# Performance work log

Measured on AMD Instinct MI355X. Metric: run time of the kernel, lower is better.

## Reference

```python
"""Hybrid decoder block (parallel head groups, Hymba-style integration).

One residual layer over all SEQ positions, causal throughout:
  1. x += W_out( concat[ retention heads | stick-breaking heads ] )( RMSNorm(x) )
     A single combined input projection produces the columns of both head groups.
     - retention group (RetNet): rotary q/k, multi-scale per-head exponential decay,
       chunkwise-recurrent form (parallel inside 128-token chunks, recurrent state
       across chunks), per-head RMS group norm, swish output gate.
     - stick-breaking group: QK-norm, beta = sigmoid(q.k/sqrt(d)), weight
       beta[t,s] * prod_{s<j<t}(1-beta[t,j]) in log space, strictly causal,
       swept in 128-query blocks, no positional encoding.
  2. x += cross-attention (4 heads, QK-norm, softmax) into 256 memory tokens.
  3. x += squared-ReLU MLP (hidden 4*D_MODEL).
Inputs:  x (BATCH, SEQ, D_MODEL) f32, mem (BATCH, 256, D_MODEL) f32,
         positions (BATCH, SEQ) int32, per-layer weights stacked on a DEPTH axis.
Output:  (BATCH, SEQ, D_MODEL).
"""
import jax, jax.numpy as jnp
from jax import lax

D_MODEL = 1024
BATCH = 4
SEQ = 4096
DEPTH = 1

MEM_LEN = 256
RET_WIDTH = D_MODEL // 2
RET_HEADS = 4
RET_DK = RET_WIDTH // RET_HEADS
RET_DV = RET_WIDTH // RET_HEADS
SB_WIDTH = D_MODEL - RET_WIDTH
SB_HEADS = 8
SB_DH = SB_WIDTH // SB_HEADS
MIX_WIDTH = RET_WIDTH + SB_WIDTH
IN_COLS = 4 * RET_WIDTH + 3 * SB_WIDTH
X_HEADS = 4
X_DH = D_MODEL // X_HEADS
D_FF = 4 * D_MODEL
CHUNK = 128
Q_BLOCK = 128
ROPE_BASE = 10000.0
EPS = 1e-6


def rms_norm(t, gain):
    tf = t.astype(jnp.float32)
    return tf * lax.rsqrt(jnp.mean(tf * tf, axis=-1, keepdims=True) + EPS) * gain.astype(jnp.float32)


def split_heads(t, n_heads):
    b, s, _ = t.shape
    return t.reshape(b, s, n_heads, -1).transpose(0, 2, 1, 3)


def merge_heads(t):
    b, h, s, d = t.shape
    return t.transpose(0, 2, 1, 3).reshape(b, s, h * d)


def rotary(t, positions):
    d = t.shape[-1]
    inv_freq = ROPE_BASE ** (-jnp.arange(0, d, 2, dtype=jnp.float32) / d)
    ang = positions.astype(jnp.float32)[:, None, :, None] * inv_freq
    cos, sin = jnp.cos(ang), jnp.sin(ang)
    tf = t.astype(jnp.float32)
    t1, t2 = tf[..., : d // 2], tf[..., d // 2:]
    return jnp.concatenate([t1 * cos - t2 * sin, t2 * cos + t1 * sin], axis=-1)


def chunkwise_retention(q, k, v):
    b, h, s, dk = q.shape
    dv = v.shape[-1]
    n_chunks = s // CHUNK
    log_gamma = jnp.log1p(-(2.0 ** (-5.0 - jnp.arange(h, dtype=jnp.float32))))
    idx = jnp.arange(CHUNK, dtype=jnp.float32)
    rel = idx[:, None] - idx[None, :]
    causal = rel >= 0
    decay_in = jnp.where(causal, jnp.exp(log_gamma[:, None, None] * jnp.where(causal, rel, 0.0)), 0.0)
    q_decay = jnp.exp(log_gamma[:, None] * (idx + 1.0))
    k_decay = jnp.exp(log_gamma[:, None] * (CHUNK - 1.0 - idx))
    chunk_decay = jnp.exp(log_gamma * CHUNK)

    def to_chunks(t):
        return t.astype(jnp.float32).reshape(b, h, n_chunks, CHUNK, -1).transpose(2, 0, 1, 3, 4)

    qc, kc, vc = to_chunks(q), to_chunks(k), to_chunks(v)

    def step(state, inp):
        qi, ki, vi = inp
        scores = jnp.einsum('bhqd,bhkd->bhqk', qi, ki) * decay_in
        out = (jnp.einsum('bhqk,bhkv->bhqv', scores, vi)
               + jnp.einsum('bhqd,bhdv->bhqv', qi * q_decay[None, :, :, None], state))
        state = (state * chunk_decay[None, :, None, None]
                 + jnp.einsum('bhkd,bhkv->bhdv', ki * k_decay[None, :, :, None], vi))
        return state, out

    state0 = jnp.zeros((b, h, dk, dv), jnp.float32)
    _, out = lax.scan(step, state0, (qc, kc, vc))
    return out.transpose(1, 2, 0, 3, 4).reshape(b, h, s, dv)


def stick_breaking_attention(q, k, v):
    b, h, s, d = q.shape
    scale = d ** -0.5
    n_blocks = s // Q_BLOCK
    qb = q.astype(jnp.float32).reshape(b, h, n_blocks, Q_BLOCK, d).transpose(2, 0, 1, 3, 4)
    kf = k.astype(jnp.float32)
    vf = v.astype(jnp.float32)
    kpos = jnp.arange(s)

    def block(args):
        qi, start = args
        z = jnp.einsum('bhqd,bhkd->bhqk', qi, kf) * scale
        qpos = start + jnp.arange(Q_BLOCK)
        mask = kpos[None, :] < qpos[:, None]
        log_beta = jax.nn.log_sigmoid(z)
        log_one_minus = jnp.where(mask, jax.nn.log_sigmoid(-z), 0.0)
        tail = lax.cumsum(log_one_minus, axis=3, reverse=True) - log_one_minus
        w = jnp.where(mask, jnp.exp(log_beta + tail), 0.0)
        return jnp.einsum('bhqk,bhkd->bhqd', w, vf)

    starts = jnp.arange(n_blocks, dtype=jnp.int32) * Q_BLOCK
    out = lax.map(block, (qb, starts))
    return out.transpose(1, 2, 0, 3, 4).reshape(b, h, s, d)


def setup_inputs(seed: int = 0) -> dict:
    key = jax.random.key(seed)
    ks = jax.random.split(key, 20)

    def w(k, shape, fan_in):
        return jax.random.normal(k, shape, jnp.float32) * (fan_in ** -0.5)

    def gain(k, shape):
        return 1.0 + 0.02 * jax.random.normal(k, shape, jnp.float32)

    x = jax.random.normal(ks[0], (BATCH, SEQ, D_MODEL), jnp.float32)
    mem = jax.random.normal(ks[1], (BATCH, MEM_LEN, D_MODEL), jnp.float32)
    offset = jax.random.randint(ks[2], (BATCH,), 0, 1024, dtype=jnp.int32)
    positions = (offset[:, None] + jnp.arange(SEQ, dtype=jnp.int32)[None, :]).astype(jnp.int32)
    return {
        "x": x,
        "mem": mem,
        "positions": positions,
        "g_mix": gain(ks[3], (DEPTH, D_MODEL)),
        "w_in": w(ks[4], (DEPTH, D_MODEL, IN_COLS), D_MODEL),
        "ret_gn_g": gain(ks[5], (DEPTH, RET_HEADS, RET_DV)),
        "sb_q_g": gain(ks[6], (DEPTH, SB_HEADS, SB_DH)),
        "sb_k_g": gain(ks[7], (DEPTH, SB_HEADS, SB_DH)),
        "w_out": w(ks[8], (DEPTH, MIX_WIDTH, D_MODEL), MIX_WIDTH),
        "g_xattn": gain(ks[9], (DEPTH, D_MODEL)),
        "g_mem": gain(ks[10], (DEPTH, D_MODEL)),
        "w_xq": w(ks[11], (DEPTH, D_MODEL, D_MODEL), D_MODEL),
        "w_xkv": w(ks[12], (DEPTH, D_MODEL, 2 * D_MODEL), D_MODEL),
        "xq_g": gain(ks[13], (DEPTH, X_HEADS, X_DH)),
        "xk_g": gain(ks[14], (DEPTH, X_HEADS, X_DH)),
        "w_xo": w(ks[15], (DEPTH, D_MODEL, D_MODEL), D_MODEL),
        "g_mlp": gain(ks[16], (DEPTH, D_MODEL)),
        "w_up": w(ks[17], (DEPTH, D_MODEL, D_FF), D_MODEL),
        "w_down": w(ks[18], (DEPTH, D_FF, D_MODEL), D_FF),
    }


def reference(x, mem, positions, g_mix, w_in, ret_gn_g, sb_q_g, sb_k_g, w_out,
              g_xattn, g_mem, w_xq, w_xkv, xq_g, xk_g, w_xo, g_mlp, w_up, w_down):
    R, S = RET_WIDTH, SB_WIDTH
    for layer in range(DEPTH):
        h = rms_norm(x, g_mix[layer])
        proj = h @ w_in[layer].astype(jnp.float32)
        rq, rk, rv, rg, sq, sk, sv = jnp.split(
            proj, [R, 2 * R, 3 * R, 4 * R, 4 * R + S, 4 * R + 2 * S], axis=-1)

        rq = rotary(split_heads(rq, RET_HEADS), positions)
        rk = rotary(split_heads(rk, RET_HEADS), positions) * (RET_DK ** -0.5)
        ro = chunkwise_retention(rq, rk, split_heads(rv, RET_HEADS))
        ro = rms_norm(ro, ret_gn_g[layer][None, :, None, :])
        ro = merge_heads(ro) * jax.nn.silu(rg)

        sq = rms_norm(split_heads(sq, SB_HEADS), sb_q_g[layer][None, :, None, :])
        sk = rms_norm(split_heads(sk, SB_HEADS), sb_k_g[layer][None, :, None, :])
        so = merge_heads(stick_breaking_attention(sq, sk, split_heads(sv, SB_HEADS)))

        mix = jnp.concatenate([ro, so], axis=-1)
        x = x + (mix @ w_out[layer].astype(jnp.float32)).astype(x.dtype)

        hx = rms_norm(x, g_xattn[layer])
        m = rms_norm(mem, g_mem[layer])
        xq = rms_norm(split_heads(hx @ w_xq[layer].astype(jnp.float32), X_HEADS),
                      xq_g[layer][None, :, None, :])
        xk, xv = jnp.split(m @ w_xkv[layer].astype(jnp.float32), 2, axis=-1)
        xk = rms_norm(split_heads(xk, X_HEADS), xk_g[layer][None, :, None, :])
        xv = split_heads(xv, X_HEADS)
        scores = jnp.einsum('bhqd,bhkd->bhqk', xq, xk) * (X_DH ** -0.5)
        probs = jax.nn.softmax(scores, axis=-1)
        xo = merge_heads(jnp.einsum('bhqk,bhkd->bhqd', probs, xv))
        x = x + (xo @ w_xo[layer].astype(jnp.float32)).astype(x.dtype)

        hm = rms_norm(x, g_mlp[layer])
        up = jnp.square(jax.nn.relu(hm @ w_up[layer].astype(jnp.float32)))
        x = x + (up @ w_down[layer].astype(jnp.float32)).astype(x.dtype)
    return x
```

## Files before the change

kernel.hip:

```cpp
#include <hip/hip_runtime.h>
#include <stdint.h>
#include <cstdio>

#define LAS __attribute__((address_space(3)))
#define GAS __attribute__((address_space(1)))
typedef unsigned short bf16;
typedef short bf16x8 __attribute__((ext_vector_type(8)));
typedef float f32x4 __attribute__((ext_vector_type(4)));
typedef unsigned u32x4 __attribute__((ext_vector_type(4)));
typedef unsigned u32x2 __attribute__((ext_vector_type(2)));
typedef GAS unsigned gu32;

#ifndef MK_N_LAUNCHES
#define MK_N_LAUNCHES 1
#endif
constexpr int NPHASE = 11;
#ifndef PROBE_MASK
#define PROBE_MASK 0
#endif
constexpr int NWAVES = 8, NTHR = 512;

constexpr int BATCH = 4, SEQ = 4096, DM = 1024, M = BATCH * SEQ;
constexpr int NIN = 3584, FF = 4096, MEML = 256, MROWS = BATCH * MEML;
constexpr int NPROJ = 2560, P_RQ = 0, P_RK = 512, P_RG = 1024, P_SQ = 1536, P_SK = 2048;
// ... 332 lines not shown
#pragma unroll
        for (int ai = 0; ai < 2; ++ai)
#pragma unroll
            for (int m = 0; m < 4; ++m) {
                const int gr = u.pm * 256 + ai * 128 + wr * 64 + m * 16 + fr, b = gr >> 12, sq = gr & (SEQ - 1);
                const float s = rinv1[gr];
                f32x4 a[2][2];
#pragma unroll
                for (int bj = 0; bj < 2; ++bj) { a[bj][0] = acc[ai][bj][m][0] * s; a[bj][1] = acc[ai][bj][m][1] * s; }
                if (seg <= 1) {
                    const int g = 4 * wc + fq;
                    const f32x4* c4 = (const f32x4*)(cs + (size_t)gr * 64 + 4 * g);
                    const f32x4 c01 = c4[0], c23 = c4[1];
                    const f32x4 cosv = (f32x4){c01[0], c01[2], c23[0], c23[2]}, sinv = (f32x4){c01[1], c01[3], c23[1], c23[3]};
                    const float eidx = (float)((gr & 127) + 1);
#pragma unroll
                    for (int bj = 0; bj < 2; ++bj) {
                        const int h = 2 * half + bj;
                        const float e = eidx * lg2gamma(h);
                        const float sc = (seg == 0) ? __builtin_amdgcn_exp2f(e) : 0.08838834764831845f * __builtin_amdgcn_exp2f(-e);
                        const f32x4 x = a[bj][0], y = a[bj][1];
                        const f32x4 o1 = (x * cosv - y * sinv) * sc, o2 = (y * cosv + x * sinv) * sc;
                        const u32x4 w = pack8u(o1, o2);
                        *(u32x4*)(proj + (size_t)gr * NPROJ + (seg == 0 ? P_RQ : P_RK) + h * 128 + 8 * g) = w;
                        if (seg == 1) store_T8(T, (size_t)b * NT + TC_RK + h * 128 + 8 * g, sq, w);
                    }
                } else if (seg == 4 || seg == 5) {
                    float ss = 0.f;
#pragma unroll
                    for (int bj = 0; bj < 2; ++bj)
#pragma unroll
                        for (int n = 0; n < 2; ++n) { const f32x4 t = a[bj][n] * a[bj][n]; ss += (t[0] + t[1]) + (t[2] + t[3]); }
                    ss += __shfl_xor(ss, 16); ss += __shfl_xor(ss, 32);
                    const float inv = rsqrtf(ss * (1.f / 64.f) + EPS);
                    const int head = 4 * half + wc;
                    const float* gp = (seg == 4 ? sb_q_g : sb_k_g) + head * 64 + 8 * fq;
#pragma unroll
                    for (int bj = 0; bj < 2; ++bj) {
                        const f32x4 g0 = *(const f32x4*)(gp + 32 * bj), g1 = *(const f32x4*)(gp + 32 * bj + 4);
                        const u32x4 w = pack8u(a[bj][0] * g0 * inv, a[bj][1] * g1 * inv);
                        *(u32x4*)(proj + (size_t)gr * NPROJ + (seg == 4 ? P_SQ : P_SK) + head * 64 + 32 * bj + 8 * fq) = w;
                    }
                } else if (seg == 3) {
#pragma unroll
                    for (int bj = 0; bj < 2; ++bj) *(u32x4*)(proj + (size_t)gr * NPROJ + P_RG + half * 256 + 128 * bj + 32 * wc + 8 * fq) = pack8u(a[bj][0], a[bj][1]);
                } else {
                    const int chb = (seg == 2 ? TC_RV : TC_SV) + half * 256 + 32 * wc + 8 * fq;
#pragma unroll
                    for (int bj = 0; bj < 2; ++bj) store_T8(T, (size_t)b * NT + chb + 128 * bj, sq, pack8u(a[bj][0], a[bj][1]));
                }
            }
    }
};
struct EpiResid {
    static constexpr bool PERM = true, AFTER_DRAIN = false;
    const float* resid; float* out; bf16* xb; float* ssq;
    __device__ __forceinline__ void operator()(const f32x4 (&acc)[2][2][4][2], const pg8::Unit& u, int wr, int wc, int fr, int fq) const {
#pragma unroll
        for (int ai = 0; ai < 2; ++ai)
#pragma unroll
            for (int m = 0; m < 4; ++m) {
                const int gr = u.pm * 256 + ai * 128 + wr * 64 + m * 16 + fr;
                float ss = 0.f;
#pragma unroll
                for (int bj = 0; bj < 2; ++bj) {
                    const size_t o = (size_t)gr * DM + u.pn * 256 + 128 * bj + 32 * wc + 8 * fq;
                    const f32x4 v0 = acc[ai][bj][m][0] + *(const f32x4*)(resid + o), v1 = acc[ai][bj][m][1] + *(const f32x4*)(resid + o + 4);
                    *(f32x4*)(out + o) = v0; *(f32x4*)(out + o + 4) = v1;
                    *(u32x4*)(xb + o) = pack8u(v0, v1);
                    const f32x4 t = v0 * v0 + v1 * v1; ss += (t[0] + t[1]) + (t[2] + t[3]);
                }
                ss += __shfl_xor(ss, 16); ss += __shfl_xor(ss, 32);
                if (fq == 0) ssq[(size_t)gr * 16 + u.pn * 4 + wc] = ss;
            }
    }
};
struct EpiXQ {
    static constexpr bool PERM = true, AFTER_DRAIN = false;
    bf16* xq; const float* ssq2; float* ssqq;
    __device__ __forceinline__ void operator()(const f32x4 (&acc)[2][2][4][2], const pg8::Unit& u, int wr, int wc, int fr, int fq) const {
#pragma unroll
        for (int ai = 0; ai < 2; ++ai)
#pragma unroll
            for (int m = 0; m < 4; ++m) {
                const int gr = u.pm * 256 + ai * 128 + wr * 64 + m * 16 + fr;
                const float rinv = rsqrtf(sum16(ssq2 + (size_t)gr * 16) * (1.f / DM) + EPS);
                float ss = 0.f;
#pragma unroll
                for (int bj = 0; bj < 2; ++bj) {
                    const f32x4 v0 = acc[ai][bj][m][0] * rinv, v1 = acc[ai][bj][m][1] * rinv;
                    *(u32x4*)(xq + (size_t)gr * DM + u.pn * 256 + 128 * bj + 32 * wc + 8 * fq) = pack8u(v0, v1);
                    const f32x4 t = v0 * v0 + v1 * v1; ss += (t[0] + t[1]) + (t[2] + t[3]);
                }
                ss += __shfl_xor(ss, 16); ss += __shfl_xor(ss, 32);
                if (fq == 0) ssqq[(size_t)gr * 16 + u.pn * 4 + wc] = ss;
            }
    }
};
struct EpiUp {
    static constexpr bool PERM = true, AFTER_DRAIN = false;
    bf16* hid; const float* ssq3;
    __device__ __forceinline__ void operator()(const f32x4 (&acc)[2][2][4][2], const pg8::Unit& u, int wr, int wc, int fr, int fq) const {
#pragma unroll
        for (int ai = 0; ai < 2; ++ai)
#pragma unroll
            for (int m = 0; m < 4; ++m) {
                const int gr = u.pm * 256 + ai * 128 + wr * 64 + m * 16 + fr;
                const float rinv = rsqrtf(sum16(ssq3 + (size_t)gr * 16) * (1.f / DM) + EPS);
#pragma unroll
                for (int bj = 0; bj < 2; ++bj) {
                    f32x4 v0 = acc[ai][bj][m][0] * rinv, v1 = acc[ai][bj][m][1] * rinv;
#pragma unroll
                    for (int e = 0; e < 4; ++e) { const float t0 = fmaxf(v0[e], 0.f), t1 = fmaxf(v1[e], 0.f); v0[e] = t0 * t0; v1[e] = t1 * t1; }
                    *(u32x4*)(hid + (size_t)gr * FF + u.pn * 256 + 128 * bj + 32 * wc + 8 * fq) = pack8u(v0, v1);
                }
            }
    }
};
struct EpiDown {
    static constexpr bool PERM = true, AFTER_DRAIN = false;
    float* out;
    __device__ __forceinline__ void operator()(const f32x4 (&acc)[2][2][4][2], const pg8::Unit& u, int wr, int wc, int fr, int fq) const {
#pragma unroll
        for (int ai = 0; ai < 2; ++ai)
#pragma unroll
            for (int m = 0; m < 4; ++m) {
                const int gr = u.pm * 256 + ai * 128 + wr * 64 + m * 16 + fr;
#pragma unroll
                for (int bj = 0; bj < 2; ++bj) {
                    const size_t o = (size_t)gr * DM + u.pn * 256 + 128 * bj + 32 * wc + 8 * fq;
                    const f32x4 r0 = *(const f32x4*)(out + o), r1 = *(const f32x4*)(out + o + 4);
                    *(f32x4*)(out + o) = acc[ai][bj][m][0] + r0; *(f32x4*)(out + o + 4) = acc[ai][bj][m][1] + r1;
                }
            }
    }
};
template <class Epi>
__device__ __forceinline__ void gemm_big(const Frame& F, const bf16* A, const bf16* Bt, int N, int K, const Epi& E) {
    pg8::Gemm g{A, Bt, M, N, K}; pg8::StaticOrder S; S.init(M, N, F.G, F.bid);
    pg8::gemm_phase<Epi, pg8::StaticOrder, true, true>(F.lds, g, S, E);
}

constexpr int LDA_S = 72, LDC_S = 260;
template <class Epi>
__device__ void gemm_phase_v1(const Frame& F, const bf16* A, const bf16* Bt, int Mr, int N, int K, const Epi& E) {
    const int tid = F.tid, lane = F.lane, wave = F.wave;
    const int wr = wave >> 2, wc = wave & 3;
    const int nN = N / 256, nU = (Mr / 128) * nN, nk = K / 64;
    LAS bf16* As = (LAS bf16*)F.lds;
    LAS bf16* Bs = (LAS bf16*)(F.lds + 128 * LDA_S * 2);
    LAS float* Cs = (LAS float*)F.lds;
    const int lr = tid >> 3, lc = (tid & 7) * 8;
    for (int u = F.bid; u < nU; u += F.G) {
        const int pm = u / nN, pn = u % nN;
        const bf16* Ag = A + (size_t)(pm * 128 + lr) * K + lc;
        const bf16* Bg = Bt + (size_t)(pn * 256 + lr) * K + lc;
        f32x4 acc[4][4];
#pragma unroll
        for (int i = 0; i < 4; ++i)
#pragma unroll
            for (int j = 0; j < 4; ++j) acc[i][j] = (f32x4){0.f, 0.f, 0.f, 0.f};
        u32x4 ra[2], rb[4];
#pragma unroll
        for (int i = 0; i < 2; ++i) ra[i] = *(const u32x4*)(Ag + (size_t)(64 * i) * K);
#pragma unroll
        for (int i = 0; i < 4; ++i) rb[i] = *(const u32x4*)(Bg + (size_t)(64 * i) * K);
        for (int kt = 0; kt < nk; ++kt) {
            __syncthreads();
#pragma unroll
            for (int i = 0; i < 2; ++i) *(LAS u32x4*)(As + (lr + 64 * i) * LDA_S + lc) = ra[i];
#pragma unroll
            for (int i = 0; i < 4; ++i) *(LAS u32x4*)(Bs + (lr + 64 * i) * LDA_S + lc) = rb[i];
            __syncthreads();
            if (kt + 1 < nk) {
#pragma unroll
                for (int i = 0; i < 2; ++i) ra[i] = *(const u32x4*)(Ag + (size_t)(64 * i) * K + (kt + 1) * 64);
#pragma unroll
                for (int i = 0; i < 4; ++i) rb[i] = *(const u32x4*)(Bg + (size_t)(64 * i) * K + (kt + 1) * 64);
            }
#pragma unroll
            for (int kk = 0; kk < 2; ++kk) {
                bf16x8 a[4], b[4];
#pragma unroll
                for (int i = 0; i < 4; ++i) a[i] = *(LAS bf16x8*)(As + (wr * 64 + i * 16 + (lane & 15)) * LDA_S + kk * 32 + (lane >> 4) * 8);
// ... 12 lines not shown
            for (int j = 0; j < 4; ++j)
#pragma unroll
                for (int r = 0; r < 4; ++r) Cs[(wr * 64 + i * 16 + (lane >> 4) * 4 + r) * LDC_S + wc * 64 + j * 16 + (lane & 15)] = acc[i][j][r];
        __syncthreads();
        const bool tr = E.transposed(pn);
        for (int rr = 0; rr < 16; ++rr) {
            const int row = wave * 16 + rr;
            f32x4 v = *(LAS f32x4*)(Cs + row * LDC_S + lane * 4);
            v = E(v, pm * 128 + row, pn, lane);
            if (tr) *(LAS f32x4*)(Cs + row * LDC_S + lane * 4) = v;
        }
        if (tr) { __syncthreads(); E.store_T(Cs, pm, pn, tid); }
    }
    __syncthreads();
}

struct EpiMemKV {
    bf16* memk; bf16* memvT; const float* rinvm; const float* xk_g;
    __device__ __forceinline__ bool transposed(int pn) const { return pn >= 4; }
    __device__ __forceinline__ void store_T(LAS float* Cs, int pm, int pn, int tid) const {
#pragma unroll
        for (int it = 0; it < 8; ++it) {
            const int item = it * NTHR + tid, rg = item & 15, col = item >> 4;
            float f[8];
#pragma unroll
            for (int i = 0; i < 8; ++i) f[i] = Cs[(rg * 8 + i) * LDC_S + col];
            u32x4 o; o[0] = pk2(f[0], f[1]); o[1] = pk2(f[2], f[3]); o[2] = pk2(f[4], f[5]); o[3] = pk2(f[6], f[7]);
            const int row0 = pm * 128 + rg * 8, b = row0 / MEML, key = row0 % MEML;
            *(u32x4*)(memvT + ((size_t)(b * 4 + pn - 4) * 256 + col) * MEML + key) = o;
        }
    }
    __device__ __forceinline__ f32x4 operator()(f32x4 v, int gr, int pn, int lane) const {
        v = v * rinvm[gr];
        if (pn < 4) {
            float ss = wave_sum(v[0] * v[0] + v[1] * v[1] + v[2] * v[2] + v[3] * v[3]);
            const float inv = rsqrtf(ss * (1.f / 256.f) + EPS);
            const float* g = xk_g + pn * 256 + 4 * lane;
            v[0] *= inv * g[0]; v[1] *= inv * g[1]; v[2] *= inv * g[2]; v[3] *= inv * g[3];
            u32x2 o; o[0] = pk2(v[0], v[1]); o[1] = pk2(v[2], v[3]);
            *(u32x2*)(memk + (size_t)gr * DM + pn * 256 + 4 * lane) = o;
        }
        return v;
    }
};

typedef float f32x16 __attribute__((ext_vector_type(16)));
#define MFMA32(a, b, c) __builtin_amdgcn_mfma_f32_32x32x16_bf16((a), (b), (c), 0, 0, 0)
__device__ __forceinline__ bf16x8 pack8(float a0, float a1, float a2, float a3, float a4, float a5, float a6, float a7) {
    u32x4 p; p[0] = pk2(a0, a1); p[1] = pk2(a2, a3); p[2] = pk2(a4, a5); p[3] = pk2(a6, a7);
    return __builtin_bit_cast(bf16x8, p);
}
__device__ void sb_mfma(const Frame& F, const bf16* proj, const bf16* T, bf16* mix) {
    const int lane = F.lane, r = lane & 31, hh = lane >> 5;
    const int gw = F.bid * NWAVES + F.wave, GW = F.G * NWAVES;
    const float c1 = 0.18033688011112042f;
    for (int u = gw; u < BATCH * 8 * 128; u += GW) {
        const int qb = 127 - (u & 127), hd = (u >> 7) & 7, b = u >> 10;
        const int q0 = qb * 32;
        const float gq = wave_max(fabsf(F.sb_q_g[hd * 64 + lane])), gk = wave_max(fabsf(F.sb_k_g[hd * 64 + lane]));
        const float thresh = 152.f + c1 * 64.f * gq * gk * 1.02f;
        bf16x8 qf[4];
        {
            const bf16* qp = proj + ((size_t)b * SEQ + q0 + r) * NPROJ + P_SQ + hd * 64 + 8 * hh;
#pragma unroll
            for (int s = 0; s < 4; ++s) qf[s] = *(const bf16x8*)(qp + 16 * s);
        }
        f32x16 o0, o1;
#pragma unroll
        for (int i = 0; i < 16; ++i) { o0[i] = 0.f; o1[i] = 0.f; }
        float carry = 0.f;
        const bf16* vbase = T + ((size_t)b * NT + TC_SV + hd * 64 + r) * SEQ + 4 * hh;
        for (int k0 = q0; k0 >= 0; k0 -= 32) {
            bf16x8 kf[4];
            {
                const bf16* kp = proj + ((size_t)b * SEQ + k0 + r) * NPROJ + P_SK + hd * 64 + 8 * hh;
#pragma unroll
                for (int s = 0; s < 4; ++s) kf[s] = *(const bf16x8*)(kp + 16 * s);
            }
            u32x2 vl[2][2][2];
#pragma unroll
            for (int n = 0; n < 2; ++n)
#pragma unroll
                for (int ks = 0; ks < 2; ++ks) {
                    const bf16* vp = vbase + (size_t)(32 * n) * SEQ + k0 + 16 * ks;
                    vl[n][ks][0] = *(const u32x2*)(vp); vl[n][ks][1] = *(const u32x2*)(vp + 8);
                }
            f32x16 x;
#pragma unroll
            for (int i = 0; i < 16; ++i) x[i] = 0.f;
#pragma unroll
            for (int s = 0; s < 4; ++s) x = MFMA32(kf[s], qf[s], x);
            const bool diag = (k0 == q0);
            f32x16 tt, ll;
#pragma unroll
            for (int i = 0; i < 16; ++i) {
                const int key = (i & 3) + 8 * (i >> 2) + 4 * hh;
                const bool valid = !diag || (key < r);
                const float t = x[i] * c1;
                const float l = __builtin_amdgcn_logf(1.f + __builtin_amdgcn_exp2f(t));
                tt[i] = valid ? t : -1e30f; ll[i] = valid ? l : 0.f;
            }
            float gt[4], pt[4];
#pragma unroll
            for (int g = 0; g < 4; ++g) {
                ll[4 * g + 2] += ll[4 * g + 3]; ll[4 * g + 1] += ll[4 * g + 2]; ll[4 * g] += ll[4 * g + 1];
                gt[g] = ll[4 * g]; pt[g] = __shfl_xor(gt[g], 32);
            }
            const float T0 = gt[0] + pt[0], T1 = gt[1] + pt[1], T2 = gt[2] + pt[2], T3 = gt[3] + pt[3];
            const float R2 = T3, R1 = R2 + T2, R0 = R1 + T1;
            float bs[4];
            bs[0] = carry + R0 + (hh == 0 ? pt[0] : 0.f); bs[1] = carry + R1 + (hh == 0 ? pt[1] : 0.f);
            bs[2] = carry + R2 + (hh == 0 ? pt[2] : 0.f); bs[3] = carry + (hh == 0 ? pt[3] : 0.f);
            carry += R0 + T0;
#pragma unroll
            for (int i = 0; i < 16; ++i) x[i] = __builtin_amdgcn_exp2f(tt[i] - (bs[i >> 2] + ll[i]));
#pragma unroll
            for (int ks = 0; ks < 2; ++ks) {
                const bf16x8 pf = pack8(x[8 * ks], x[8 * ks + 1], x[8 * ks + 2], x[8 * ks + 3], x[8 * ks + 4], x[8 * ks + 5], x[8 * ks + 6], x[8 * ks + 7]);
                u32x4 v0; v0[0] = vl[0][ks][0][0]; v0[1] = vl[0][ks][0][1]; v0[2] = vl[0][ks][1][0]; v0[3] = vl[0][ks][1][1];
                u32x4 v1; v1[0] = vl[1][ks][0][0]; v1[1] = vl[1][ks][0][1]; v1[2] = vl[1][ks][1][0]; v1[3] = vl[1][ks][1][1];
                o0 = MFMA32(pf, __builtin_bit_cast(bf16x8, v0), o0);
                o1 = MFMA32(pf, __builtin_bit_cast(bf16x8, v1), o1);
            }
            if (__all(carry > thresh)) break;
        }
        bf16* op = mix + ((size_t)b * SEQ + q0 + 4 * hh) * DM + 512 + hd * 64 + r;
#pragma unroll
        for (int i = 0; i < 16; ++i) {
            const int qr = (i & 3) + 8 * (i >> 2);
            op[(size_t)qr * DM] = (bf16)f2bf(o0[i]);
            op[(size_t)qr * DM + 32] = (bf16)f2bf(o1[i]);
        }
    }
}
__device__ void ret_kv(const Frame& F, const bf16* T, float* KVs) {
    const int lane = F.lane, r = lane & 31, hh = lane >> 5, mt = F.wave >> 1, nt0 = (F.wave & 1) * 2;
    for (int u = F.bid; u < BATCH * 4 * 32; u += F.G) {
        const int c = u & 31, h = (u >> 5) & 3, b = u >> 7, s0 = c * 128;
        const bf16* vp = T + ((size_t)b * NT + TC_RV + h * 128 + 32 * mt + r) * SEQ + s0 + 8 * hh;
        const bf16* kp0 = T + ((size_t)b * NT + TC_RK + h * 128 + 32 * nt0 + r) * SEQ + s0 + 8 * hh;
        const bf16* kp1 = kp0 + (size_t)32 * SEQ;
        f32x16 a0, a1;
#pragma unroll
        for (int i = 0; i < 16; ++i) { a0[i] = 0.f; a1[i] = 0.f; }
#pragma unroll
        for (int ks = 0; ks < 8; ++ks) {
            const bf16x8 vf = *(const bf16x8*)(vp + 16 * ks), k0f = *(const bf16x8*)(kp0 + 16 * ks), k1f = *(const bf16x8*)(kp1 + 16 * ks);
            a0 = MFMA32(vf, k0f, a0); a1 = MFMA32(vf, k1f, a1);
        }
        const float g128 = __builtin_amdgcn_exp2f(128.f * lg2gamma(h));
        float* op = KVs + (size_t)u * 16384 + (size_t)(32 * mt + 4 * hh) * 128 + 32 * nt0 + r;
#pragma unroll
        for (int i = 0; i < 16; ++i) { const int row = (i & 3) + 8 * (i >> 2); op[row * 128] = a0[i] * g128; op[row * 128 + 32] = a1[i] * g128; }
    }
}
__device__ void ret_scan(const Frame& F, float* KVs, int wb, int nwb) {
    for (int it = (F.bid - wb) * NTHR + F.tid; it < 16 * 4096; it += nwb * NTHR) {
        const int bh = it >> 12, e4 = (it & 4095) * 4;
        const float g128 = __builtin_amdgcn_exp2f(128.f * lg2gamma(bh & 3));
        float* p = KVs + (size_t)bh * 32 * 16384 + e4;
        f32x4 st = (f32x4){0.f, 0.f, 0.f, 0.f};
#pragma unroll 1
        for (int cb = 0; cb < 4; ++cb) {
            f32x4 t[8];
#pragma unroll
            for (int c = 0; c < 8; ++c) t[c] = *(const f32x4*)(p + (size_t)(cb * 8 + c) * 16384);
#pragma unroll
            for (int c = 0; c < 8; ++c) { *(f32x4*)(p + (size_t)(cb * 8 + c) * 16384) = st; st = st * g128 + t[c]; }
        }
    }
}
__device__ void ret_out(const Frame& F, const bf16* proj, const bf16* T, const float* KVs, bf16* mix) {
    const int lane = F.lane, r = lane & 31, hh = lane >> 5;
    const int gw = F.bid * NWAVES + F.wave, GW = F.G * NWAVES;
    for (int wu = gw; wu < BATCH * 4 * 32 * 4; wu += GW) {
        const int u = wu >> 2, wq = wu & 3, c = u & 31, h = (u >> 5) & 3, b = u >> 7;
        const int q0 = c * 128 + 32 * wq;
        bf16x8 qf[8];
        {
            const bf16* qp = proj + ((size_t)b * SEQ + q0 + r) * NPROJ + P_RQ + h * 128 + 8 * hh;
#pragma unroll
            for (int s = 0; s < 8; ++s) qf[s] = *(const bf16x8*)(qp + 16 * s);
        }
        f32x16 o[4];
#pragma unroll
        for (int n = 0; n < 4; ++n)
#pragma unroll
            for (int i = 0; i < 16; ++i) o[n][i] = 0.f;
        {
            const float* sp = KVs + (size_t)u * 16384 + (size_t)r * 128 + 8 * hh;
#pragma unroll
            for (int n = 0; n < 4; ++n)
#pragma unroll
                for (int ks = 0; ks < 8; ++ks) {
                    const f32x4 lo = *(const f32x4*)(sp + n * 32 * 128 + 16 * ks), hi = *(const f32x4*)(sp + n * 32 * 128 + 16 * ks + 4);
                    o[n] = MFMA32(qf[ks], pack8(lo[0], lo[1], lo[2], lo[3], hi[0], hi[1], hi[2], hi[3]), o[n]);
                }
        }
        for (int kt = 0; kt <= wq; ++kt) {
            const int k0 = c * 128 + 32 * kt;
            f32x16 x;
#pragma unroll
            for (int i = 0; i < 16; ++i) x[i] = 0.f;
            {
                const bf16* kp = proj + ((size_t)b * SEQ + k0 + r) * NPROJ + P_RK + h * 128 + 8 * hh;
#pragma unroll
                for (int s = 0; s < 8; ++s) x = MFMA32(*(const bf16x8*)(kp + 16 * s), qf[s], x);
            }
            if (kt == wq) {
#pragma unroll
                for (int i = 0; i < 16; ++i) { const int key = (i & 3) + 8 * (i >> 2) + 4 * hh; x[i] = (key <= r) ? x[i] : 0.f; }
            }
#pragma unroll
            for (int ks = 0; ks < 2; ++ks) {
                const bf16x8 pf = pack8(x[8 * ks], x[8 * ks + 1], x[8 * ks + 2], x[8 * ks + 3], x[8 * ks + 4], x[8 * ks + 5], x[8 * ks + 6], x[8 * ks + 7]);
#pragma unroll
                for (int n = 0; n < 4; ++n) {
                    const bf16* vp = T + ((size_t)b * NT + TC_RV + h * 128 + 32 * n + r) * SEQ + k0 + 16 * ks + 4 * hh;
                    const u32x2 lo = *(const u32x2*)(vp), hi = *(const u32x2*)(vp + 8);
                    u32x4 vv; vv[0] = lo[0]; vv[1] = lo[1]; vv[2] = hi[0]; vv[3] = hi[1];
                    o[n] = MFMA32(pf, __builtin_bit_cast(bf16x8, vv), o[n]);
                }
            }
        }
#pragma unroll
        for (int i = 0; i < 16; ++i) {
            float ss = o[0][i] * o[0][i] + o[1][i] * o[1][i] + o[2][i] * o[2][i] + o[3][i] * o[3][i];
            ss += __shfl_xor(ss, 1); ss += __shfl_xor(ss, 2); ss += __shfl_xor(ss, 4); ss += __shfl_xor(ss, 8); ss += __shfl_xor(ss, 16);
            const float inv = rsqrtf(ss * (1.f / 128.f) + EPS);
            const size_t row = (size_t)b * SEQ + q0 + (i & 3) + 8 * (i >> 2) + 4 * hh;
#pragma unroll
            for (int n = 0; n < 4; ++n) {
                const int dv = h * 128 + 32 * n + r;
                const float g = bf2f(proj[row * NPROJ + P_RG + dv]);
                const float val = o[n][i] * inv * F.ret_gn_g[dv] * (g / (1.f + __expf(-g)));
                mix[row * DM + dv] = (bf16)f2bf(val);
            }
        }
    }
}
constexpr int XK_ROW = 528, XV_ROW = 80, XV_OFF = 32 * XK_ROW, XBUF = XV_OFF + 256 * XV_ROW;
__device__ void xattn_mfma(const Frame& F, const bf16* xq, const float* ssqq, const bf16* memk, const bf16* memvT, bf16* xo) {
    const int tid = F.tid, lane = F.lane, r = lane & 31, hh = lane >> 5, qg = F.wave >> 1, dh = F.wave & 1;
    const int kr = (r & ~12) | ((r & 4) << 1) | ((r & 8) >> 1);
    for (int u = F.bid; u < BATCH * 4 * 32; u += F.G) {
        const int qblk = u & 31, h = (u >> 5) & 3, b = u >> 7, q0 = qblk * 128 + 32 * qg;
        const bf16* kg = memk + ((size_t)b * MEML + (tid >> 5)) * DM + h * 256 + (tid & 31) * 8;
        const bf16* vg = memvT + ((size_t)(b * 4 + h) * 256 + (tid >> 2)) * MEML + (tid & 3) * 8;
        const int kl = (tid >> 5) * XK_ROW + (tid & 31) * 16, vl = XV_OFF + (tid >> 2) * XV_ROW + (tid & 3) * 16;
        u32x4 sk0 = *(const u32x4*)(kg), sk1 = *(const u32x4*)(kg + (size_t)16 * DM), sv0 = *(const u32x4*)(vg), sv1 = *(const u32x4*)(vg + (size_t)128 * MEML);
        bf16x8 qf[16];
        {
            const size_t grow = (size_t)b * SEQ + q0 + r;
            const f32x4 pq = *(const f32x4*)(ssqq + grow * 16 + h * 4);
            const float sc = rsqrtf(((pq[0] + pq[1]) + (pq[2] + pq[3])) * (1.f / 256.f) + EPS) * 0.09016844005556021f;
            const bf16* qp = xq + grow * DM + h * 256 + 8 * hh;
            const float* gp = F.xq_g + h * 256 + 8 * hh;
#pragma unroll
            for (int s = 0; s < 16; ++s) {
                const u32x4 v = *(const u32x4*)(qp + 16 * s);
                const f32x4 g0 = *(const f32x4*)(gp + 16 * s), g1 = *(const f32x4*)(gp + 16 * s + 4);
                qf[s] = pack8(bflo(v[0]) * sc * g0[0], bfhi(v[0]) * sc * g0[1], bflo(v[1]) * sc * g0[2], bfhi(v[1]) * sc * g0[3],
                              bflo(v[2]) * sc * g1[0], bfhi(v[2]) * sc * g1[1], bflo(v[3]) * sc * g1[2], bfhi(v[3]) * sc * g1[3]);
            }
        }
        *(LAS u32x4*)(F.lds + kl) = sk0; *(LAS u32x4*)(F.lds + kl + 16 * XK_ROW) = sk1; *(LAS u32x4*)(F.lds + vl) = sv0; *(LAS u32x4*)(F.lds + vl + 128 * XV_ROW) = sv1;
        __syncthreads();
        f32x16 o[4];
#pragma unroll
        for (int n = 0; n < 4; ++n)
#pragma unroll
            for (int i = 0; i < 16; ++i) o[n][i] = 0.f;
        float m = 0.f, l = 0.f;
        for (int kt = 0; kt < 8; ++kt) {
            LAS unsigned char* buf = F.lds + (kt & 1) * XBUF;
            if (kt < 7) { sk0 = *(const u32x4*)(kg + (size_t)(kt + 1) * 32 * DM); sk1 = *(const u32x4*)(kg + (size_t)((kt + 1) * 32 + 16) * DM); sv0 = *(const u32x4*)(vg + (kt + 1) * 32); sv1 = *(const u32x4*)(vg + (size_t)128 * MEML + (kt + 1) * 32); }
            f32x16 x;
#pragma unroll
            for (int i = 0; i < 16; ++i) x[i] = 0.f;
#pragma unroll
            for (int s = 0; s < 16; ++s) x = MFMA32(*(LAS bf16x8*)(buf + kr * XK_ROW + 32 * s + 16 * hh), qf[s], x);
            float tmax = x[0];
#pragma unroll
            for (int i = 1; i < 16; ++i) tmax = fmaxf(tmax, x[i]);
            tmax = fmaxf(tmax, __shfl_xor(tmax, 32));
            if (kt == 0) m = tmax;
            else if (__any(tmax > m + 8.f)) {
                const float mn = fmaxf(m, tmax), alpha = __builtin_amdgcn_exp2f(m - mn);
                m = mn; l *= alpha;
#pragma unroll
                for (int i = 0; i < 16; ++i) {
                    const float ai = __shfl(alpha, (i & 3) + 8 * (i >> 2) + 4 * hh);
#pragma unroll
// ... 68 lines not shown
            if (rep) GRID_BAR();
            conv_weight<true>(F, F.w_in, F.g_mix, Wt_in, DM, NIN);
            conv_weight<false>(F, F.w_out, nullptr, Wt_out, DM, DM);
            conv_weight<false>(F, F.w_xq, F.g_xattn, Wt_xq, DM, DM);
            conv_weight<false>(F, F.w_xkv, F.g_mem, Wt_xkv, DM, 2 * DM);
            conv_weight<false>(F, F.w_xo, nullptr, Wt_xo, DM, DM);
            conv_weight<false>(F, F.w_up, F.g_mlp, Wt_up, DM, FF);
            conv_weight<false>(F, F.w_down, nullptr, Wt_dn, FF, DM);
            rows_prep(F, F.x, xb, rinv1, M);
            rows_prep(F, F.mem, memb, rinvm, MROWS);
            rope_table(F, cs);
        }
        if (BOTH(0)) GRID_BAR();
    }
    if (IN(1)) {
#pragma nounroll
        for (int rep = 0; rep < (((PROBE_MASK >> 1) & 1) ? 2 : 1); ++rep) {
            if (rep) GRID_BAR();
            { EpiInProj E{proj, rinv1, cs, F.sb_q_g, F.sb_k_g, T}; gemm_big(F, xb, Wt_in, NIN, DM, E); }
        }
        if (BOTH(1)) GRID_BAR();
    }
    if (IN(2)) {
#pragma nounroll
        for (int rep = 0; rep < (((PROBE_MASK >> 2) & 1) ? 2 : 1); ++rep) {
            if (rep) GRID_BAR();
            ret_kv(F, T, KVs);
            sb_mfma(F, proj, T, mix);
        }
        if (BOTH(2)) GRID_BAR();
    }
    if (IN(3)) {
#pragma nounroll
        for (int rep = 0; rep < (((PROBE_MASK >> 3) & 1) ? 2 : 1); ++rep) {
            if (rep) GRID_BAR();
            const int nmk = (F.G > 128) ? 64 : 0;
            if (nmk == 0 || F.bid < nmk) { Frame Fm = F; if (nmk) Fm.G = nmk; EpiMemKV E{memk, memvT, rinvm, F.xk_g}; gemm_phase_v1(Fm, memb, Wt_xkv, MROWS, 2 * DM, DM, E); }
            if (nmk == 0 || F.bid >= nmk) ret_scan(F, KVs, nmk, F.G - nmk);
        }
        if (BOTH(3)) GRID_BAR();
    }
    if (IN(4)) {
#pragma nounroll
        for (int rep = 0; rep < (((PROBE_MASK >> 4) & 1) ? 2 : 1); ++rep) {
            if (rep) GRID_BAR();
            ret_out(F, proj, T, KVs, mix);
        }
        if (BOTH(4)) GRID_BAR();
    }
    if (IN(5)) {
#pragma nounroll
        for (int rep = 0; rep < (((PROBE_MASK >> 5) & 1) ? 2 : 1); ++rep) {
            if (rep) GRID_BAR();
            EpiResid E{F.x, F.out, x1b, ssq2}; gemm_big(F, mix, Wt_out, DM, DM, E);
        }
        if (BOTH(5)) GRID_BAR();
    }
    if (IN(6)) {
#pragma nounroll
        for (int rep = 0; rep < (((PROBE_MASK >> 6) & 1) ? 2 : 1); ++rep) {
            if (rep) GRID_BAR();
            EpiXQ E{xq, ssq2, ssqq}; gemm_big(F, x1b, Wt_xq, DM, DM, E);
        }
        if (BOTH(6)) GRID_BAR();
    }
    if (IN(7)) {
#pragma nounroll
        for (int rep = 0; rep < (((PROBE_MASK >> 7) & 1) ? 2 : 1); ++rep) {
            if (rep) GRID_BAR();
            xattn_mfma(F, xq, ssqq, memk, memvT, xo);
        }
        if (BOTH(7)) GRID_BAR();
    }
    if (IN(8)) {
#pragma nounroll
        for (int rep = 0; rep < (((PROBE_MASK >> 8) & 1) ? 2 : 1); ++rep) {
            if (rep) GRID_BAR();
            EpiResid E{F.out, F.out, x2b, ssq3}; gemm_big(F, xo, Wt_xo, DM, DM, E);
        }
        if (BOTH(8)) GRID_BAR();
    }
    if (IN(9)) {
#pragma nounroll
        for (int rep = 0; rep < (((PROBE_MASK >> 9) & 1) ? 2 : 1); ++rep) {
            if (rep) GRID_BAR();
            EpiUp E{hid, ssq3}; gemm_big(F, x2b, Wt_up, FF, DM, E);
        }
        if (BOTH(9)) GRID_BAR();
    }
    if (IN(10)) {
#pragma nounroll
        for (int rep = 0; rep < (((PROBE_MASK >> 10) & 1) ? 2 : 1); ++rep) {
            if (rep) GRID_BAR();
            EpiDown E{F.out}; gemm_big(F, hid, Wt_dn, DM, FF, E);
        }
    }
#undef IN
#undef BOTH
}

extern "C" void kernel_launch(void* const* d_in, const int* in_sizes, int n_in, void* d_out, int out_size, void* d_ws, size_t ws_size, hipStream_t stream) {
    static int grid = 0;
    if (grid == 0) {
        if (n_in != 19 || in_sizes[0] != M * DM || out_size != M * DM || ws_size < WS_END) { fprintf(stderr, "kernel_launch: unexpected shapes (n_in %d, in0 %d, out %d, ws %zu); nothing launched\n", n_in, n_in > 0 ? in_sizes[0] : -1, out_size, ws_size); grid = -1; return; }
        int dev = 0, cus = 0, per_cu = 0;
        if (hipGetDevice(&dev) != hipSuccess || hipDeviceGetAttribute(&cus, hipDeviceAttributeMultiprocessorCount, dev) != hipSuccess) { grid = -1; return; }
        if (hipFuncSetAttribute((const void*)fwd_kernel, hipFuncAttributeMaxDynamicSharedMemorySize, LDS_BYTES) != hipSuccess) { fprintf(stderr, "kernel_launch: hipFuncSetAttribute failed\n"); grid = -1; return; }
        if (hipOccupancyMaxActiveBlocksPerMultiprocessor(&per_cu, (const void*)fwd_kernel, NTHR, LDS_BYTES) != hipSuccess || per_cu < 1) fprintf(stderr, "kernel_launch: occupancy query reports %d per CU\n", per_cu);
        (void)hipGetLastError();
        grid = cus;
    }
    if (grid < 0) return;
    (void)hipMemsetAsync((char*)d_ws + WS_CTL, 0, CTL_ZERO_BYTES, stream);
    Args a{};
    for (int i = 0; i < 19; ++i) a.in[i] = d_in[i];
    a.out = (float*)d_out; a.ws = (unsigned char*)d_ws;
    for (int li = 0; li < MK_N_LAUNCHES; ++li) {
        a.ph_lo = (MK_N_LAUNCHES == NPHASE) ? li : 0; a.ph_hi = (MK_N_LAUNCHES == NPHASE) ? li + 1 : NPHASE; a.li = li; a.pad = 0;
        hipLaunchKernelGGL(fwd_kernel, dim3(grid), dim3(NTHR), LDS_BYTES, stream, a);
    }
}
```

Baseline: 830.1 us.

## Keep residual stream in bf16, prefetch stick-breaking K/V, stage retention output via LDS

The residual epilogues stop writing the fp32 intermediate to the output and read back the bf16 copies (x1b, x2b) as the residual. This removes two fp32 round trips of the activation but loses precision in the residual path. The stick-breaking kernel now software-prefetches the next K/V block into registers and uses a permuted key-row order so V fragments load as full 16-byte vectors. Its output is staged through LDS so global stores are coalesced. Retention output is restructured per workgroup: the state, K and V tiles go into shared memory and are shared across waves, with a cross-wave group-norm reduction and LDS-staged coalesced stores.

```diff
diff --git a/kernel.hip b/kernel.hip
--- a/kernel.hip
+++ b/kernel.hip
@@ -408,9 +408,10 @@
             }
     }
 };
+template <bool RES_BF16>
 struct EpiResid {
     static constexpr bool PERM = true, AFTER_DRAIN = false;
-    const float* resid; float* out; bf16* xb; float* ssq;
+    const void* resid; bf16* xb; float* ssq;
     __device__ __forceinline__ void operator()(const f32x4 (&acc)[2][2][4][2], const pg8::Unit& u, int wr, int wc, int fr, int fq) const {
 #pragma unroll
         for (int ai = 0; ai < 2; ++ai)
@@ -421,8 +422,10 @@
 #pragma unroll
                 for (int bj = 0; bj < 2; ++bj) {
                     const size_t o = (size_t)gr * DM + u.pn * 256 + 128 * bj + 32 * wc + 8 * fq;
-                    const f32x4 v0 = acc[ai][bj][m][0] + *(const f32x4*)(resid + o), v1 = acc[ai][bj][m][1] + *(const f32x4*)(resid + o + 4);
-                    *(f32x4*)(out + o) = v0; *(f32x4*)(out + o + 4) = v1;
+                    f32x4 r0, r1;
+                    if (RES_BF16) { const u32x4 rw = *(const u32x4*)((const bf16*)resid + o); r0 = (f32x4){bflo(rw[0]), bfhi(rw[0]), bflo(rw[1]), bfhi(rw[1])}; r1 = (f32x4){bflo(rw[2]), bfhi(rw[2]), bflo(rw[3]), bfhi(rw[3])}; }
+                    else { r0 = *(const f32x4*)((const float*)resid + o); r1 = *(const f32x4*)((const float*)resid + o + 4); }
+                    const f32x4 v0 = acc[ai][bj][m][0] + r0, v1 = acc[ai][bj][m][1] + r1;
                     *(u32x4*)(xb + o) = pack8u(v0, v1);
                     const f32x4 t = v0 * v0 + v1 * v1; ss += (t[0] + t[1]) + (t[2] + t[3]);
                 }
@@ -475,7 +478,7 @@
 };
 struct EpiDown {
     static constexpr bool PERM = true, AFTER_DRAIN = false;
-    float* out;
+    const bf16* resid; float* out;
     __device__ __forceinline__ void operator()(const f32x4 (&acc)[2][2][4][2], const pg8::Unit& u, int wr, int wc, int fr, int fq) const {
 #pragma unroll
         for (int ai = 0; ai < 2; ++ai)
@@ -485,7 +488,8 @@
 #pragma unroll
                 for (int bj = 0; bj < 2; ++bj) {
                     const size_t o = (size_t)gr * DM + u.pn * 256 + 128 * bj + 32 * wc + 8 * fq;
-                    const f32x4 r0 = *(const f32x4*)(out + o), r1 = *(const f32x4*)(out + o + 4);
+                    const u32x4 rw = *(const u32x4*)(resid + o);
+                    const f32x4 r0 = (f32x4){bflo(rw[0]), bfhi(rw[0]), bflo(rw[1]), bfhi(rw[1])}, r1 = (f32x4){bflo(rw[2]), bfhi(rw[2]), bflo(rw[3]), bfhi(rw[3])};
                     *(f32x4*)(out + o) = acc[ai][bj][m][0] + r0; *(f32x4*)(out + o + 4) = acc[ai][bj][m][1] + r1;
                 }
             }
@@ -604,39 +608,45 @@
 }
 __device__ void sb_mfma(const Frame& F, const bf16* proj, const bf16* T, bf16* mix) {
     const int lane = F.lane, r = lane & 31, hh = lane >> 5;
+    const int kr = (r & ~12) | ((r & 4) << 1) | ((r & 8) >> 1);
     const int gw = F.bid * NWAVES + F.wave, GW = F.G * NWAVES;
     const float c1 = 0.18033688011112042f;
+    LAS bf16* os = (LAS bf16*)(F.lds + F.wave * 4608);
     for (int u = gw; u < BATCH * 8 * 128; u += GW) {
         const int qb = 127 - (u & 127), hd = (u >> 7) & 7, b = u >> 10;
         const int q0 = qb * 32;
         const float gq = wave_max(fabsf(F.sb_q_g[hd * 64 + lane])), gk = wave_max(fabsf(F.sb_k_g[hd * 64 + lane]));
         const float thresh = 152.f + c1 * 64.f * gq * gk * 1.02f;
-        bf16x8 qf[4];
+        const bf16* kbase = proj + ((size_t)b * SEQ + kr) * NPROJ + P_SK + hd * 64 + 8 * hh;
+        const bf16* vbase = T + ((size_t)b * NT + TC_SV + hd * 64 + r) * SEQ + 8 * hh;
+        bf16x8 qf[4], kn[4], vn[4];
         {
             const bf16* qp = proj + ((size_t)b * SEQ + q0 + r) * NPROJ + P_SQ + hd * 64 + 8 * hh;
 #pragma unroll
             for (int s = 0; s < 4; ++s) qf[s] = *(const bf16x8*)(qp + 16 * s);
+#pragma unroll
+            for (int s = 0; s < 4; ++s) kn[s] = *(const bf16x8*)(kbase + (size_t)q0 * NPROJ + 16 * s);
+#pragma unroll
+            for (int n = 0; n < 2; ++n)
+#pragma unroll
+                for (int ks = 0; ks < 2; ++ks) vn[2 * n + ks] = *(const bf16x8*)(vbase + (size_t)(32 * n) * SEQ + q0 + 16 * ks);
         }
         f32x16 o0, o1;
 #pragma unroll
         for (int i = 0; i < 16; ++i) { o0[i] = 0.f; o1[i] = 0.f; }
         float carry = 0.f;
-        const bf16* vbase = T + ((size_t)b * NT + TC_SV + hd * 64 + r) * SEQ + 4 * hh;
         for (int k0 = q0; k0 >= 0; k0 -= 32) {
-            bf16x8 kf[4];
-            {
-                const bf16* kp = proj + ((size_t)b * SEQ + k0 + r) * NPROJ + P_SK + hd * 64 + 8 * hh;
-#pragma unroll
-                for (int s = 0; s < 4; ++s) kf[s] = *(const bf16x8*)(kp + 16 * s);
-            }
-            u32x2 vl[2][2][2];
-#pragma unroll
-            for (int n = 0; n < 2; ++n)
-#pragma unroll
-                for (int ks = 0; ks < 2; ++ks) {
-                    const bf16* vp = vbase + (size_t)(32 * n) * SEQ + k0 + 16 * ks;
-                    vl[n][ks][0] = *(const u32x2*)(vp); vl[n][ks][1] = *(const u32x2*)(vp + 8);
-                }
+            bf16x8 kf[4], vf[4];
+#pragma unroll
+            for (int s = 0; s < 4; ++s) { kf[s] = kn[s]; vf[s] = vn[s]; }
+            if (k0 >= 32) {
+#pragma unroll
+                for (int s = 0; s < 4; ++s) kn[s] = *(const bf16x8*)(kbase + (size_t)(k0 - 32) * NPROJ + 16 * s);
+#pragma unroll
+                for (int n = 0; n < 2; ++n)
+#pragma unroll
+                    for (int ks = 0; ks < 2; ++ks) vn[2 * n + ks] = *(const bf16x8*)(vbase + (size_t)(32 * n) * SEQ + (k0 - 32) + 16 * ks);
+            }
             f32x16 x;
 #pragma unroll
             for (int i = 0; i < 16; ++i) x[i] = 0.f;
@@ -646,45 +656,46 @@
             f32x16 tt, ll;
 #pragma unroll
             for (int i = 0; i < 16; ++i) {
-                const int key = (i & 3) + 8 * (i >> 2) + 4 * hh;
+                const int key = 16 * (i >> 3) + 8 * hh + (i & 7);
                 const bool valid = !diag || (key < r);
                 const float t = x[i] * c1;
                 const float l = __builtin_amdgcn_logf(1.f + __builtin_amdgcn_exp2f(t));
                 tt[i] = valid ? t : -1e30f; ll[i] = valid ? l : 0.f;
             }
-            float gt[4], pt[4];
-#pragma unroll
-            for (int g = 0; g < 4; ++g) {
-                ll[4 * g + 2] += ll[4 * g + 3]; ll[4 * g + 1] += ll[4 * g + 2]; ll[4 * g] += ll[4 * g + 1];
-                gt[g] = ll[4 * g]; pt[g] = __shfl_xor(gt[g], 32);
-            }
-            const float T0 = gt[0] + pt[0], T1 = gt[1] + pt[1], T2 = gt[2] + pt[2], T3 = gt[3] + pt[3];
-            const float R2 = T3, R1 = R2 + T2, R0 = R1 + T1;
-            float bs[4];
-            bs[0] = carry + R0 + (hh == 0 ? pt[0] : 0.f); bs[1] = carry + R1 + (hh == 0 ? pt[1] : 0.f);
-            bs[2] = carry + R2 + (hh == 0 ? pt[2] : 0.f); bs[3] = carry + (hh == 0 ? pt[3] : 0.f);
-            carry += R0 + T0;
-#pragma unroll
-            for (int i = 0; i < 16; ++i) x[i] = __builtin_amdgcn_exp2f(tt[i] - (bs[i >> 2] + ll[i]));
+#pragma unroll
+            for (int g = 0; g < 2; ++g)
+#pragma unroll
+                for (int e = 6; e >= 0; --e) ll[8 * g + e] += ll[8 * g + e + 1];
+            const float tlo = ll[0], thi = ll[8], plo = __shfl_xor(tlo, 32), phi = __shfl_xor(thi, 32);
+            const float blo = carry + (hh == 0 ? (plo + thi + phi) : (phi + thi)), bhi = carry + (hh == 0 ? phi : 0.f);
+            carry += (tlo + thi) + (plo + phi);
+#pragma unroll
+            for (int i = 0; i < 16; ++i) x[i] = __builtin_amdgcn_exp2f(tt[i] - ((i < 8 ? blo : bhi) + ll[i]));
 #pragma unroll
             for (int ks = 0; ks < 2; ++ks) {
                 const bf16x8 pf = pack8(x[8 * ks], x[8 * ks + 1], x[8 * ks + 2], x[8 * ks + 3], x[8 * ks + 4], x[8 * ks + 5], x[8 * ks + 6], x[8 * ks + 7]);
-                u32x4 v0; v0[0] = vl[0][ks][0][0]; v0[1] = vl[0][ks][0][1]; v0[2] = vl[0][ks][1][0]; v0[3] = vl[0][ks][1][1];
-                u32x4 v1; v1[0] = vl[1][ks][0][0]; v1[1] = vl[1][ks][0][1]; v1[2] = vl[1][ks][1][0]; v1[3] = vl[1][ks][1][1];
-                o0 = MFMA32(pf, __builtin_bit_cast(bf16x8, v0), o0);
-                o1 = MFMA32(pf, __builtin_bit_cast(bf16x8, v1), o1);
+                o0 = MFMA32(pf, vf[ks], o0);
+                o1 = MFMA32(pf, vf[2 + ks], o1);
             }
             if (__all(carry > thresh)) break;
         }
-        bf16* op = mix + ((size_t)b * SEQ + q0 + 4 * hh) * DM + 512 + hd * 64 + r;
+        CBAR();
 #pragma unroll
         for (int i = 0; i < 16; ++i) {
-            const int qr = (i & 3) + 8 * (i >> 2);
-            op[(size_t)qr * DM] = (bf16)f2bf(o0[i]);
-            op[(size_t)qr * DM + 32] = (bf16)f2bf(o1[i]);
-        }
-    }
-}
+            const int qr = (i & 3) + 8 * (i >> 2) + 4 * hh;
+            os[qr * 72 + r] = (bf16)f2bf(o0[i]);
+            os[qr * 72 + 32 + r] = (bf16)f2bf(o1[i]);
+        }
+        CBAR();
+#pragma unroll
+        for (int i = 0; i < 4; ++i) {
+            const int id = i * 64 + lane, row = id >> 3, ch = id & 7;
+            *(u32x4*)(mix + ((size_t)b * SEQ + q0 + row) * DM + 512 + hd * 64 + ch * 8) = *(LAS u32x4*)(os + row * 72 + ch * 8);
+        }
+        CBAR();
+    }
+}
+
 __device__ void ret_kv(const Frame& F, const bf16* T, float* KVs) {
     const int lane = F.lane, r = lane & 31, hh = lane >> 5, mt = F.wave >> 1, nt0 = (F.wave & 1) * 2;
     for (int u = F.bid; u < BATCH * 4 * 32; u += F.G) {
@@ -722,75 +733,92 @@
         }
     }
 }
+constexpr int RO_ROW = 272, RO_ST = 0, RO_KT = 128 * RO_ROW, RO_VT = 2 * 128 * RO_ROW, RO_OS = 3 * 128 * RO_ROW, RO_OSW = 32 * 144, RO_SS = RO_OS + 8 * RO_OSW;
 __device__ void ret_out(const Frame& F, const bf16* proj, const bf16* T, const float* KVs, bf16* mix) {
-    const int lane = F.lane, r = lane & 31, hh = lane >> 5;
-    const int gw = F.bid * NWAVES + F.wave, GW = F.G * NWAVES;
-    for (int wu = gw; wu < BATCH * 4 * 32 * 4; wu += GW) {
-        const int u = wu >> 2, wq = wu & 3, c = u & 31, h = (u >> 5) & 3, b = u >> 7;
-        const int q0 = c * 128 + 32 * wq;
+    const int tid = F.tid, lane = F.lane, r = lane & 31, hh = lane >> 5, qg = F.wave >> 1, dh = F.wave & 1;
+    const int kr = (r & ~12) | ((r & 4) << 1) | ((r & 8) >> 1);
+    LAS unsigned char* L = F.lds;
+    LAS float* ssx = (LAS float*)(L + RO_SS);
+    for (int u = F.bid; u < BATCH * 4 * 32; u += F.G) {
+        const int c = u & 31, h = (u >> 5) & 3, b = u >> 7, q0 = c * 128 + 32 * qg;
+        f32x4 sst[8]; u32x4 skt[4], svt[4];
+        {
+            const float* sp = KVs + (size_t)u * 16384;
+#pragma unroll
+            for (int i = 0; i < 8; ++i) sst[i] = *(const f32x4*)(sp + (size_t)(i * NTHR + tid) * 4);
+            const bf16* kp = proj + ((size_t)b * SEQ + c * 128) * NPROJ + P_RK + h * 128;
+            const bf16* vp = T + ((size_t)b * NT + TC_RV + h * 128) * SEQ + c * 128;
+#pragma unroll
+            for (int i = 0; i < 4; ++i) { const int id = i * NTHR + tid, row = id >> 4, ch = id & 15; skt[i] = *(const u32x4*)(kp + (size_t)row * NPROJ + ch * 8); svt[i] = *(const u32x4*)(vp + (size_t)row * SEQ + ch * 8); }
+        }
         bf16x8 qf[8];
         {
             const bf16* qp = proj + ((size_t)b * SEQ + q0 + r) * NPROJ + P_RQ + h * 128 + 8 * hh;
 #pragma unroll
             for (int s = 0; s < 8; ++s) qf[s] = *(const bf16x8*)(qp + 16 * s);
         }
-        f32x16 o[4];
-#pragma unroll
-        for (int n = 0; n < 4; ++n)
+#pragma unroll
+        for (int i = 0; i < 8; ++i) { const int id = i * NTHR + tid, row = id >> 5, c4 = id & 31; u32x2 w; w[0] = pk2(sst[i][0], sst[i][1]); w[1] = pk2(sst[i][2], sst[i][3]); *(LAS u32x2*)(L + RO_ST + row * RO_ROW + c4 * 8) = w; }
+#pragma unroll
+        for (int i = 0; i < 4; ++i) { const int id = i * NTHR + tid, row = id >> 4, ch = id & 15; *(LAS u32x4*)(L + RO_KT + row * RO_ROW + ch * 16) = skt[i]; *(LAS u32x4*)(L + RO_VT + row * RO_ROW + ch * 16) = svt[i]; }
+        __syncthreads();
+        f32x16 o[2];
+#pragma unroll
+        for (int n = 0; n < 2; ++n)
 #pragma unroll
             for (int i = 0; i < 16; ++i) o[n][i] = 0.f;
-        {
-            const float* sp = KVs + (size_t)u * 16384 + (size_t)r * 128 + 8 * hh;
-#pragma unroll
-            for (int n = 0; n < 4; ++n)
-#pragma unroll
-                for (int ks = 0; ks < 8; ++ks) {
-                    const f32x4 lo = *(const f32x4*)(sp + n * 32 * 128 + 16 * ks), hi = *(const f32x4*)(sp + n * 32 * 128 + 16 * ks + 4);
-                    o[n] = MFMA32(qf[ks], pack8(lo[0], lo[1], lo[2], lo[3], hi[0], hi[1], hi[2], hi[3]), o[n]);
-                }
-        }
-        for (int kt = 0; kt <= wq; ++kt) {
-            const int k0 = c * 128 + 32 * kt;
+#pragma unroll
+        for (int ks = 0; ks < 8; ++ks)
+#pragma unroll
+            for (int n = 0; n < 2; ++n) o[n] = MFMA32(qf[ks], *(LAS bf16x8*)(L + RO_ST + (32 * (2 * dh + n) + r) * RO_ROW + 32 * ks + 16 * hh), o[n]);
+        for (int kt = 0; kt <= qg; ++kt) {
             f32x16 x;
 #pragma unroll
             for (int i = 0; i < 16; ++i) x[i] = 0.f;
-            {
-                const bf16* kp = proj + ((size_t)b * SEQ + k0 + r) * NPROJ + P_RK + h * 128 + 8 * hh;
-#pragma unroll
-                for (int s = 0; s < 8; ++s) x = MFMA32(*(const bf16x8*)(kp + 16 * s), qf[s], x);
-            }
-            if (kt == wq) {
-#pragma unroll
-                for (int i = 0; i < 16; ++i) { const int key = (i & 3) + 8 * (i >> 2) + 4 * hh; x[i] = (key <= r) ? x[i] : 0.f; }
+#pragma unroll
+            for (int s = 0; s < 8; ++s) x = MFMA32(*(LAS bf16x8*)(L + RO_KT + (32 * kt + kr) * RO_ROW + 32 * s + 16 * hh), qf[s], x);
+            if (kt == qg) {
+#pragma unroll
+                for (int i = 0; i < 16; ++i) { const int key = 16 * (i >> 3) + 8 * hh + (i & 7); x[i] = (key <= r) ? x[i] : 0.f; }
             }
 #pragma unroll
             for (int ks = 0; ks < 2; ++ks) {
                 const bf16x8 pf = pack8(x[8 * ks], x[8 * ks + 1], x[8 * ks + 2], x[8 * ks + 3], x[8 * ks + 4], x[8 * ks + 5], x[8 * ks + 6], x[8 * ks + 7]);
 #pragma unroll
-                for (int n = 0; n < 4; ++n) {
-                    const bf16* vp = T + ((size_t)b * NT + TC_RV + h * 128 + 32 * n + r) * SEQ + k0 + 16 * ks + 4 * hh;
-                    const u32x2 lo = *(const u32x2*)(vp), hi = *(const u32x2*)(vp + 8);
-                    u32x4 vv; vv[0] = lo[0]; vv[1] = lo[1]; vv[2] = hi[0]; vv[3] = hi[1];
-                    o[n] = MFMA32(pf, __builtin_bit_cast(bf16x8, vv), o[n]);
-                }
-            }
-        }
+                for (int n = 0; n < 2; ++n) o[n] = MFMA32(pf, *(LAS bf16x8*)(L + RO_VT + (32 * (2 * dh + n) + r) * RO_ROW + (32 * kt + 16 * ks + 8 * hh) * 2), o[n]);
+            }
+        }
+        float ssr[16];
 #pragma unroll
         for (int i = 0; i < 16; ++i) {
-            float ss = o[0][i] * o[0][i] + o[1][i] * o[1][i] + o[2][i] * o[2][i] + o[3][i] * o[3][i];
+            float ss = o[0][i] * o[0][i] + o[1][i] * o[1][i];
             ss += __shfl_xor(ss, 1); ss += __shfl_xor(ss, 2); ss += __shfl_xor(ss, 4); ss += __shfl_xor(ss, 8); ss += __shfl_xor(ss, 16);
-            const float inv = rsqrtf(ss * (1.f / 128.f) + EPS);
-            const size_t row = (size_t)b * SEQ + q0 + (i & 3) + 8 * (i >> 2) + 4 * hh;
-#pragma unroll
-            for (int n = 0; n < 4; ++n) {
-                const int dv = h * 128 + 32 * n + r;
+            ssr[i] = ss;
+            if (r == 0) ssx[F.wave * 32 + (i & 3) + 8 * (i >> 2) + 4 * hh] = ss;
+        }
+        __syncthreads();
+        LAS bf16* os = (LAS bf16*)(L + RO_OS + F.wave * RO_OSW);
+#pragma unroll
+        for (int i = 0; i < 16; ++i) {
+            const int qr = (i & 3) + 8 * (i >> 2) + 4 * hh;
+            const float inv = rsqrtf((ssr[i] + ssx[(F.wave ^ 1) * 32 + qr]) * (1.f / 128.f) + EPS);
+            const size_t row = (size_t)b * SEQ + q0 + qr;
+#pragma unroll
+            for (int n = 0; n < 2; ++n) {
+                const int dv = h * 128 + 64 * dh + 32 * n + r;
                 const float g = bf2f(proj[row * NPROJ + P_RG + dv]);
-                const float val = o[n][i] * inv * F.ret_gn_g[dv] * (g / (1.f + __expf(-g)));
-                mix[row * DM + dv] = (bf16)f2bf(val);
-            }
-        }
-    }
-}
+                os[qr * 72 + 32 * n + r] = (bf16)f2bf(o[n][i] * inv * F.ret_gn_g[dv] * (g / (1.f + __expf(-g))));
+            }
+        }
+        CBAR();
+#pragma unroll
+        for (int i = 0; i < 4; ++i) {
+            const int id = i * 64 + lane, row = id >> 3, ch = id & 7;
+            *(u32x4*)(mix + ((size_t)b * SEQ + q0 + row) * DM + h * 128 + 64 * dh + ch * 8) = *(LAS u32x4*)(os + row * 72 + ch * 8);
+        }
+    }
+}
+
 constexpr int XK_ROW = 528, XV_ROW = 80, XV_OFF = 32 * XK_ROW, XBUF = XV_OFF + 256 * XV_ROW;
 __device__ void xattn_mfma(const Frame& F, const bf16* xq, const float* ssqq, const bf16* memk, const bf16* memvT, bf16* xo) {
     const int tid = F.tid, lane = F.lane, r = lane & 31, hh = lane >> 5, qg = F.wave >> 1, dh = F.wave & 1;
@@ -965,7 +993,7 @@
 #pragma nounroll
         for (int rep = 0; rep < (((PROBE_MASK >> 5) & 1) ? 2 : 1); ++rep) {
             if (rep) GRID_BAR();
-            EpiResid E{F.x, F.out, x1b, ssq2}; gemm_big(F, mix, Wt_out, DM, DM, E);
+            EpiResid<false> E{F.x, x1b, ssq2}; gemm_big(F, mix, Wt_out, DM, DM, E);
         }
         if (BOTH(5)) GRID_BAR();
     }
@@ -989,7 +1017,7 @@
 #pragma nounroll
         for (int rep = 0; rep < (((PROBE_MASK >> 8) & 1) ? 2 : 1); ++rep) {
             if (rep) GRID_BAR();
-            EpiResid E{F.out, F.out, x2b, ssq3}; gemm_big(F, xo, Wt_xo, DM, DM, E);
+            EpiResid<true> E{x1b, x2b, ssq3}; gemm_big(F, xo, Wt_xo, DM, DM, E);
         }
         if (BOTH(8)) GRID_BAR();
     }
@@ -1005,7 +1033,7 @@
 #pragma nounroll
         for (int rep = 0; rep < (((PROBE_MASK >> 10) & 1) ? 2 : 1); ++rep) {
             if (rep) GRID_BAR();
-            EpiDown E{F.out}; gemm_big(F, hid, Wt_dn, DM, FF, E);
+            EpiDown E{x2b, F.out}; gemm_big(F, hid, Wt_dn, DM, FF, E);
         }
     }
 #undef IN
```

Measured after the change: 754.2 us. -9.2%, faster.
